# Performance work log

Hardware: AMD Instinct MI355X
Metric: run time of the kernel (lower is better)

## Reference

```python
import math
import jax, jax.numpy as jnp
from jax import lax

D_MODEL = 1024
BATCH = 2
SEQ = 16384
DEPTH = 2

N_A_LAYERS = DEPTH // 2
N_B_LAYERS = DEPTH - N_A_LAYERS
MEM_TOKENS = 256
D_FF = 2816
HEAD_DIM = 64
MEM_HEADS = 4
MEM_WIDTH = MEM_HEADS * HEAD_DIM
MLSTM_HEADS = 4
MLSTM_HEAD_DIM = 192
MLSTM_WIDTH = MLSTM_HEADS * MLSTM_HEAD_DIM
MLSTM_CHUNK = 128
CONV_WIDTH = 4
DILATED_GROUPS = ((128, 1), (512, 4), (2048, 16))
HEADS_PER_GROUP = 4
N_DIL_HEADS = HEADS_PER_GROUP * len(DILATED_GROUPS)
DIL_WIDTH = N_DIL_HEADS * HEAD_DIM
A_IN_WIDTH = 4 * MLSTM_WIDTH + 2 * MLSTM_HEADS + MEM_WIDTH
B_IN_WIDTH = DIL_WIDTH + MEM_WIDTH
NUM_BUCKETS = 32
MAX_DISTANCE = 2048
RMS_EPS = 1e-6
NEG_INF = -1e30
ATTN_SCALE = HEAD_DIM ** -0.5


def rms_norm(x, gain):
    xf = x.astype(jnp.float32)
    y = xf * lax.rsqrt(jnp.mean(xf * xf, axis=-1, keepdims=True) + RMS_EPS)
    return (y * gain.astype(jnp.float32)).astype(x.dtype)


def swiglu(h, w_gate, w_up, w_down):
    return (jax.nn.silu(h @ w_gate) * (h @ w_up)) @ w_down


def causal_conv(x, w):
    C = x.shape[-1]
    return lax.conv_general_dilated(x, w[:, None, :].astype(x.dtype), window_strides=(1,),
                                    padding=[(w.shape[0] - 1, 0)],
                                    dimension_numbers=('NWC', 'WIO', 'NWC'),
                                    feature_group_count=C)


def t5_causal_bucket(dist):
    max_exact = NUM_BUCKETS // 2
    d_f = jnp.maximum(dist, 1).astype(jnp.float32)
    large = max_exact + (jnp.log(d_f / max_exact) / math.log(MAX_DISTANCE / max_exact)
                         * (NUM_BUCKETS - max_exact)).astype(jnp.int32)
    large = jnp.minimum(large, NUM_BUCKETS - 1)
    return jnp.where(dist < max_exact, dist, large)


def mlstm_chunkwise(q, k, v, i_pre, f_pre):
    B, S, H, DK = q.shape
    DV = v.shape[-1]
    L = MLSTM_CHUNK
    NC = S // L
    f32 = jnp.float32

    def chunks(t):
        t = t.astype(f32).reshape(B, NC, L, H, *t.shape[3:])
        return jnp.moveaxis(t, 3, 2)

    qc = chunks(q)
    kc = chunks(k) * (DK ** -0.5)
    vc = chunks(v)
    ic = chunks(i_pre)
    logf = jax.nn.log_sigmoid(chunks(f_pre))
    b = jnp.cumsum(logf, axis=-1)
    b_last = b[..., -1]
    a = b_last[..., None] - b + ic

    def step(carry, xs):
        C, n, m = carry
        k_j, v_j, a_j, bl_j = xs
        m_new = jnp.maximum(bl_j + m, jnp.max(a_j, axis=-1))
        w = jnp.exp(a_j - m_new[..., None])
        decay = jnp.exp(bl_j + m - m_new)
        C_new = decay[..., None, None] * C + jnp.einsum('bhl,bhlk,bhlv->bhkv', w, k_j, v_j)
        n_new = decay[..., None] * n + jnp.einsum('bhl,bhlk->bhk', w, k_j)
        return (C_new, n_new, m_new), (C, n, m)

    init = (jnp.zeros((B, H, DK, DV), f32), jnp.zeros((B, H, DK), f32), jnp.zeros((B, H), f32))
    xs = (jnp.moveaxis(kc, 1, 0), jnp.moveaxis(vc, 1, 0), jnp.moveaxis(a, 1, 0), jnp.moveaxis(b_last, 1, 0))
    _, (C0, n0, m0) = lax.scan(step, init, xs)
    C0 = jnp.moveaxis(C0, 0, 1)
    n0 = jnp.moveaxis(n0, 0, 1)
    m0 = jnp.moveaxis(m0, 0, 1)

    causal = jnp.tril(jnp.ones((L, L), dtype=bool))
    Dlog = jnp.where(causal, b[..., :, None] - b[..., None, :] + ic[..., None, :], NEG_INF)
    g = b + m0[..., None]
    m_t = jnp.maximum(g, jnp.max(Dlog, axis=-1))
    W = jnp.exp(Dlog - m_t[..., None]) * jnp.einsum('bchtk,bchsk->bchts', qc, kc)
    inter = jnp.exp(g - m_t)
    num = jnp.einsum('bchts,bchsv->bchtv', W, vc) + inter[..., None] * jnp.einsum('bchtk,bchkv->bchtv', qc, C0)
    den = jnp.sum(W, axis=-1) + inter * jnp.einsum('bchtk,bchk->bcht', qc, n0)
    h = num / jnp.maximum(jnp.abs(den), jnp.exp(-m_t))[..., None]
    return jnp.moveaxis(h, 2, 3).reshape(B, S, H, DV)


def dilated_group_attention(q, k, v, bias_table, window, dilation):
    B, S, H, E = q.shape
    blk = window // dilation
    span = window
    Lp = -(-S // span) * span
    nb = Lp // span
    pad = ((0, 0), (0, Lp - S), (0, 0), (0, 0))

    def to_blocks(t):
        t = jnp.pad(t.astype(jnp.float32), pad).reshape(B, Lp // dilation, dilation, H, E)
        return jnp.transpose(t, (0, 2, 1, 3, 4)).reshape(B, dilation, nb, blk, H, E)

    qb = to_blocks(q)
    kb = to_blocks(k)
    vb = to_blocks(v)
    prev = lambda t: jnp.pad(t, ((0, 0), (0, 0), (1, 0), (0, 0), (0, 0), (0, 0)))[:, :, :-1]
    kk = jnp.concatenate([prev(kb), kb], axis=3)
    vv = jnp.concatenate([prev(vb), vb], axis=3)

    qi = jnp.arange(blk)[:, None]
    kj = jnp.arange(2 * blk)[None, :]
    m_off = qi + blk - kj
    band = (m_off >= 0) & (m_off <= blk)
    bucket = t5_causal_bucket(jnp.clip(m_off, 0, blk) * dilation)
    bias = jnp.transpose(bias_table.astype(jnp.float32)[bucket], (2, 0, 1))
    n_idx = jnp.arange(nb)[:, None, None]
    allowed = band[None] & ~((n_idx == 0) & (kj[None] < blk))

    s = jnp.einsum('brnqhe,brnkhe->brnhqk', qb, kk) * ATTN_SCALE + bias
    s = jnp.where(allowed[:, None], s, NEG_INF)
    mx = jnp.max(s, axis=-1, keepdims=True)
    p = jnp.exp(s - mx)
    den = jnp.sum(p, axis=-1)
    out = jnp.einsum('brnhqk,brnkhe->brnqhe', p, vv) / jnp.moveaxis(den, 3, 4)[..., None]
    lse = mx[..., 0] + jnp.log(den)

    out = jnp.transpose(out.reshape(B, dilation, Lp // dilation, H, E), (0, 2, 1, 3, 4)).reshape(B, Lp, H, E)[:, :S]
    lse = jnp.moveaxis(lse, 3, 4).reshape(B, dilation, Lp // dilation, H)
    lse = jnp.transpose(lse, (0, 2, 1, 3)).reshape(B, Lp, H)[:, :S]
    return out, lse


def memory_cross_attention(q_mem, mem_n, w_mem_kv, q_gain, k_gain):
    B, S, _ = q_mem.shape
    M = mem_n.shape[1]
    q = rms_norm(q_mem.reshape(B, S, MEM_HEADS, HEAD_DIM), q_gain)
    kv = mem_n @ w_mem_kv
    k = rms_norm(kv[..., :MEM_WIDTH].reshape(B, M, MEM_HEADS, HEAD_DIM), k_gain)
    v = kv[..., MEM_WIDTH:].reshape(B, M, MEM_HEADS, HEAD_DIM)
    s = jnp.einsum('bshe,bmhe->bhsm', q.astype(jnp.float32), k.astype(jnp.float32)) * ATTN_SCALE
    p = jax.nn.softmax(s, axis=-1)
    out = jnp.einsum('bhsm,bmhe->bshe', p, v.astype(jnp.float32))
    return out.reshape(B, S, MEM_WIDTH).astype(q_mem.dtype)


def mlstm_mixer(h, mem_n, w_in, conv_w, gate_bias, h_gain, w_out, w_mem_kv, mq_gain, mk_gain):
    B, S, _ = h.shape
    W = MLSTM_WIDTH
    p = h @ w_in
    qk = jax.nn.silu(causal_conv(p[..., :2 * W], conv_w))
    v = p[..., 2 * W:3 * W]
    o = p[..., 3 * W:4 * W]
    gates = p[..., 4 * W:4 * W + 2 * MLSTM_HEADS].astype(jnp.float32) + gate_bias.astype(jnp.float32)
    q_mem = p[..., 4 * W + 2 * MLSTM_HEADS:]
    heads = lambda t: t.reshape(B, S, MLSTM_HEADS, MLSTM_HEAD_DIM)
    cell = mlstm_chunkwise(heads(qk[..., :W]), heads(qk[..., W:]), heads(v),
                           gates[..., :MLSTM_HEADS], gates[..., MLSTM_HEADS:])
    cell = rms_norm(cell, h_gain).reshape(B, S, W)
    h_a = (jax.nn.sigmoid(o.astype(jnp.float32)) * cell).astype(h.dtype)
    h_m = memory_cross_attention(q_mem, mem_n, w_mem_kv, mq_gain, mk_gain)
    return jnp.concatenate([h_a, h_m], axis=-1) @ w_out


def dilated_mixer(h, mem_n, k_sh, v_sh, w_q, q_gain, w_out, rel_bias, w_mem_kv, mq_gain, mk_gain):
    B, S, _ = h.shape
    p = h @ w_q
    q_d = rms_norm(p[..., :DIL_WIDTH].reshape(B, S, len(DILATED_GROUPS), HEADS_PER_GROUP, HEAD_DIM), q_gain)
    outs, lses = [], []
    for g, (window, dilation) in enumerate(DILATED_GROUPS):
        table = rel_bias[:, g * HEADS_PER_GROUP:(g + 1) * HEADS_PER_GROUP]
        o_g, l_g = dilated_group_attention(q_d[:, :, g], k_sh[:, :, g], v_sh[:, :, g], table, window, dilation)
        outs.append(o_g)
        lses.append(l_g)
    outs = jnp.stack(outs, axis=2)
    alpha = jax.nn.softmax(jnp.stack(lses, axis=2), axis=2)
    h_d = (outs * alpha[..., None]).reshape(B, S, DIL_WIDTH).astype(h.dtype)
    h_m = memory_cross_attention(p[..., DIL_WIDTH:], mem_n, w_mem_kv, mq_gain, mk_gain)
    return jnp.concatenate([h_d, h_m], axis=-1) @ w_out


def setup_inputs(seed: int = 0) -> dict:
    key = jax.random.key(seed)
    ks = iter(jax.random.split(key, 40))
    nrm = lambda shape, scale: jax.random.normal(next(ks), shape, jnp.float32) * scale
    gain = lambda shape: 1.0 + nrm(shape, 0.02)
    D, F = D_MODEL, D_FF
    return {
        'x': nrm((BATCH, SEQ, D), 1.0),
        'mem': nrm((BATCH, MEM_TOKENS, D), 1.0),
        'ffn1_norm': gain((DEPTH, D)),
        'ffn1_w_gate': nrm((DEPTH, D, F), D ** -0.5),
        'ffn1_w_up': nrm((DEPTH, D, F), D ** -0.5),
        'ffn1_w_down': nrm((DEPTH, F, D), F ** -0.5),
        'ffn2_norm': gain((DEPTH, D)),
        'ffn2_w_gate': nrm((DEPTH, D, F), D ** -0.5),
        'ffn2_w_up': nrm((DEPTH, D, F), D ** -0.5),
        'ffn2_w_down': nrm((DEPTH, F, D), F ** -0.5),
        'mix_norm': gain((DEPTH, D)),
        'mem_norm': gain((DEPTH, D)),
        'w_mem_kv': nrm((DEPTH, D, 2 * MEM_WIDTH), D ** -0.5),
        'mem_q_norm': gain((DEPTH, HEAD_DIM)),
        'mem_k_norm': gain((DEPTH, HEAD_DIM)),
        'a_w_in': nrm((N_A_LAYERS, D, A_IN_WIDTH), D ** -0.5),
        'a_conv': nrm((N_A_LAYERS, CONV_WIDTH, 2 * MLSTM_WIDTH), CONV_WIDTH ** -0.5),
        'a_gate_bias': jnp.concatenate([nrm((N_A_LAYERS, MLSTM_HEADS), 0.1),
                                        3.0 + nrm((N_A_LAYERS, MLSTM_HEADS), 0.5)], axis=-1),
        'a_h_norm': gain((N_A_LAYERS, MLSTM_HEADS, MLSTM_HEAD_DIM)),
        'a_w_out': nrm((N_A_LAYERS, MLSTM_WIDTH + MEM_WIDTH, D), (MLSTM_WIDTH + MEM_WIDTH) ** -0.5),
        'b_w_q': nrm((N_B_LAYERS, D, B_IN_WIDTH), D ** -0.5),
        'b_q_norm': gain((N_B_LAYERS, HEAD_DIM)),
        'b_w_out': nrm((N_B_LAYERS, DIL_WIDTH + MEM_WIDTH, D), (DIL_WIDTH + MEM_WIDTH) ** -0.5),
        'kv_norm': gain((D,)),
        'w_kv': nrm((D, 2 * DIL_WIDTH), D ** -0.5),
        'kv_k_norm': gain((HEAD_DIM,)),
        'rel_bias': nrm((NUM_BUCKETS, N_DIL_HEADS), 0.3),
    }


def reference(x, mem, ffn1_norm, ffn1_w_gate, ffn1_w_up, ffn1_w_down,
              ffn2_norm, ffn2_w_gate, ffn2_w_up, ffn2_w_down,
              mix_norm, mem_norm, w_mem_kv, mem_q_norm, mem_k_norm,
              a_w_in, a_conv, a_gate_bias, a_h_norm, a_w_out,
              b_w_q, b_q_norm, b_w_out, kv_norm, w_kv, kv_k_norm, rel_bias):
    B, S, _ = x.shape
    n_groups = len(DILATED_GROUPS)
    k_sh = None
    v_sh = None
    for layer in range(DEPTH):
        x = x + 0.5 * swiglu(rms_norm(x, ffn1_norm[layer]), ffn1_w_gate[layer], ffn1_w_up[layer], ffn1_w_down[layer])
        h = rms_norm(x, mix_norm[layer])
        mem_n = rms_norm(mem, mem_norm[layer])
# ... rest of the reference not shown
```

## Files before the change

### kernel.hip

```cpp
#include <hip/hip_runtime.h>
#include <hip/hip_cooperative_groups.h>
#include <stdint.h>
#include <stdio.h>
namespace cg = cooperative_groups;

typedef unsigned short bf16_t;
typedef __attribute__((ext_vector_type(8))) short bf16x8;
typedef __attribute__((ext_vector_type(4))) float f32x4;
#define LAS __attribute__((address_space(3)))
#define VMWAIT() asm volatile("s_waitcnt vmcnt(0)" ::: "memory")

constexpr int kT = 32768, kS = 16384;
constexpr int NTHR = 512, NWAVE = 8;
constexpr float EPS = 1e-6f;

constexpr size_t GU_SZ = 5632ull * 1024, DN_SZ = 1024ull * 2816, KV_SZ = 1536ull * 1024, IN_SZ = 3584ull * 1024,
                 SQ_SZ = 1024ull * 1024, MKV_SZ = 512ull * 1024;
constexpr size_t W_GU0 = 0, W_GU1 = GU_SZ, W_GU2 = 2 * GU_SZ, W_KV = 3 * GU_SZ, W_GU3 = W_KV + KV_SZ,
                 W_DN0 = W_GU3 + GU_SZ, W_DN1 = W_DN0 + DN_SZ, W_DN2 = W_DN1 + DN_SZ, W_DN3 = W_DN2 + DN_SZ,
                 W_IN = W_DN3 + DN_SZ, W_AOUT = W_IN + IN_SZ, W_BQ = W_AOUT + SQ_SZ, W_BOUT = W_BQ + SQ_SZ,
                 W_MKV0 = W_BOUT + SQ_SZ, W_MKV1 = W_MKV0 + MKV_SZ, W_END = W_MKV1 + MKV_SZ;
constexpr size_t PSZ = (size_t)kT * 768 * 2;
constexpr size_t OFF_W = 0;
constexpr size_t OFF_XB = (W_END * 2 + 255) / 256 * 256;
constexpr size_t OFF_R1 = OFF_XB + (size_t)kT * 1024 * 2;
constexpr size_t OFF_R2 = OFF_R1 + 4 * PSZ;
constexpr size_t OFF_CAT = OFF_R2 + 2 * PSZ;
constexpr size_t OFF_SSQ = OFF_CAT + (size_t)kT * 1024 * 2;
constexpr size_t OFF_G = OFF_SSQ + (size_t)kT * 16 * 4;
constexpr size_t OFF_MEMB = OFF_G + (size_t)kT * 8 * 4;
constexpr size_t OFF_SSQM = OFF_MEMB + 512ull * 1024 * 2;
constexpr size_t OFF_KMEM = OFF_SSQM + 512ull * 16 * 4;
constexpr size_t OFF_VMEM = OFF_KMEM + 2ull * 512 * 256 * 2;
constexpr size_t OFF_U = OFF_VMEM + 2ull * 512 * 256 * 2;
constexpr size_t OFF_BC = OFF_U + 1024ull * 128 * 4;
constexpr size_t OFF_EW = OFF_BC + 1024ull * 128 * 4;
constexpr size_t OFF_UMAX = OFF_EW + 1024ull * 128 * 2;
constexpr size_t OFF_BL = OFF_UMAX + 4096;
constexpr size_t OFF_M0 = OFF_BL + 4096;
constexpr size_t OFF_BAR = OFF_M0 + 4096;
constexpr size_t OFF_VTOK = OFF_BAR + 16384;
constexpr size_t OFF_END = OFF_VTOK + 2ull * 512 * 256 * 2;

struct Params {
  const float *x, *mem, *ffn1_norm, *ffn1_wg, *ffn1_wu, *ffn1_wd, *ffn2_norm, *ffn2_wg, *ffn2_wu, *ffn2_wd, *mix_norm,
      *mem_norm, *w_mem_kv, *mem_q_norm, *mem_k_norm, *a_w_in, *a_conv, *a_gate_bias, *a_h_norm, *a_w_out, *b_w_q,
      *b_q_norm, *b_w_out, *kv_norm, *w_kv, *kv_k_norm, *rel_bias;
  float* out;
  char* ws;
};

__shared__ __attribute__((aligned(16))) char smem[146432];

__device__ __forceinline__ bf16_t f2bf(float f) {
  uint32_t u = __float_as_uint(f);
  u += 0x7fffu + ((u >> 16) & 1u);
  return (bf16_t)(u >> 16);
}
__device__ __forceinline__ float bf2f(bf16_t h) { return __uint_as_float(((uint32_t)h) << 16); }
__device__ __forceinline__ float bflo(uint32_t u) { return __uint_as_float(u << 16); }
__device__ __forceinline__ float bfhi(uint32_t u) { return __uint_as_float(u & 0xffff0000u); }
__device__ __forceinline__ uint32_t pack2(float a, float b) { uint32_t r; asm("v_cvt_pk_bf16_f32 %0, %1, %2" : "=v"(r) : "v"(a), "v"(b)); return r; }
__device__ __forceinline__ float dot8(uint4 a, uint4 b) {
  return bflo(a.x) * bflo(b.x) + bfhi(a.x) * bfhi(b.x) + bflo(a.y) * bflo(b.y) + bfhi(a.y) * bfhi(b.y) +
         bflo(a.z) * bflo(b.z) + bfhi(a.z) * bfhi(b.z) + bflo(a.w) * bflo(b.w) + bfhi(a.w) * bfhi(b.w);
}
__device__ __forceinline__ float wave_sum(float v) {
  for (int o = 32; o > 0; o >>= 1) v += __shfl_xor(v, o);
  return v;
}
__device__ __forceinline__ float wave_max(float v) {
  for (int o = 32; o > 0; o >>= 1) v = fmaxf(v, __shfl_xor(v, o));
  return v;
}
__device__ __forceinline__ float dpp_ror_(float v, int) { return v; }
#define DPP_ROR_ADD(v, ctrl) v += __builtin_bit_cast(float, __builtin_amdgcn_update_dpp(0, __builtin_bit_cast(int, v), ctrl, 0xf, 0xf, false))
__device__ __forceinline__ float sum16(float v) {
  DPP_ROR_ADD(v, 0x128); DPP_ROR_ADD(v, 0x124); DPP_ROR_ADD(v, 0x122); DPP_ROR_ADD(v, 0x121);
  return v;
}
#define DPP_ROR_MAX(v, ctrl) v = fmaxf(v, __builtin_bit_cast(float, __builtin_amdgcn_update_dpp(0, __builtin_bit_cast(int, v), ctrl, 0xf, 0xf, false)))
__device__ __forceinline__ float max16(float v) {
  DPP_ROR_MAX(v, 0x128); DPP_ROR_MAX(v, 0x124); DPP_ROR_MAX(v, 0x122); DPP_ROR_MAX(v, 0x121);
  return v;
}
__device__ __forceinline__ float sigmoidf_(float x) { return __builtin_amdgcn_rcpf(1.f + __expf(-x)); }

struct WJob { size_t dst; int Nd, K; };
__device__ __forceinline__ WJob wjob(int j) {
  switch (j) {
    case 0: return {W_GU0, 5632, 1024};
    case 1: return {W_GU1, 5632, 1024};
    case 2: return {W_GU2, 5632, 1024};
    case 3: return {W_GU3, 5632, 1024};
    case 4: return {W_DN0, 1024, 2816};
    case 5: return {W_DN1, 1024, 2816};
    case 6: return {W_DN2, 1024, 2816};
    case 7: return {W_DN3, 1024, 2816};
    case 8: return {W_IN, 3584, 1024};
    case 9: return {W_AOUT, 1024, 1024};
    case 10: return {W_BQ, 1024, 1024};
    case 11: return {W_BOUT, 1024, 1024};
    case 12: return {W_KV, 1536, 1024};
    case 13: return {W_MKV0, 512, 1024};
    default: return {W_MKV1, 512, 1024};
  }
}
__device__ __forceinline__ int headmap(int r256) { const int bj = r256 >> 7, hh = (r256 & 127) >> 5, i = r256 & 31; return hh * 64 + bj * 32 + i; }
__device__ __forceinline__ void wsrc(const Params& P, int j, int n, const float*& p, int& ld, const float*& gain) {
  p = nullptr; ld = 0; gain = nullptr;
  if (j < 4) {
    int layer = j >> 1, which = j & 1;
    int pn = n >> 8, r = n & 255, bj = r >> 7, col = pn * 128 + (r & 127);
    const float* wg = which ? P.ffn2_wg : P.ffn1_wg;
    const float* wu = which ? P.ffn2_wu : P.ffn1_wu;
    p = (bj ? wu : wg) + (size_t)layer * 1024 * 2816 + col;
    ld = 2816;
    gain = (which ? P.ffn2_norm : P.ffn1_norm) + layer * 1024;
  } else if (j < 8) {
    int i = j - 4, layer = i >> 1, which = i & 1;
    p = (which ? P.ffn2_wd : P.ffn1_wd) + (size_t)layer * 2816 * 1024 + n;
    ld = 1024;
  } else if (j == 8) {
    int col = -1;
    if (n < 3072) col = n; else if (n < 3328) col = 3080 + headmap(n - 3072); else if (n < 3336) col = 3072 + (n - 3328);
    if (col >= 0) { p = P.a_w_in + col; ld = 3336; }
    gain = P.mix_norm;
  } else if (j == 9) { p = P.a_w_out + n; ld = 1024; }
  else if (j == 10) { p = P.b_w_q + (n & ~255) + headmap(n & 255); ld = 1024; gain = P.mix_norm + 1024; }
  else if (j == 11) { p = P.b_w_out + n; ld = 1024; }
  else if (j == 12) { int col = (n < 768) ? ((n & ~255) + headmap(n & 255)) : n; p = P.w_kv + col; ld = 1536; gain = P.kv_norm; }
  else { int l = j - 13; int col = (n < 256) ? headmap(n) : n; p = P.w_mem_kv + (size_t)l * 1024 * 512 + col; ld = 512; gain = P.mem_norm + l * 1024; }
}

__device__ __forceinline__ void wave_convert(const Params& P, int widx, int nwv, bool early) {
  bf16_t* W = (bf16_t*)(P.ws + OFF_W);
  const int lane = threadIdx.x & 63;
  int base = 0;
  for (int j = 0; j < 15; ++j) {
    const bool is_early = (j == 0 || j == 4 || j == 8 || j >= 13);
    if (is_early != early) continue;
    WJob wj = wjob(j);
    const int tk_cnt = wj.K >> 6, ntile = (wj.Nd >> 6) * tk_cnt;
    const int first = (widx + nwv - (base % nwv)) % nwv;
    for (int t = first; t < ntile; t += nwv) {
      const int tn = t / tk_cnt, tk = t - tn * tk_cnt, n = (tn << 6) + lane, k0 = tk << 6;
      const float* sp; int ld; const float* gain;
      wsrc(P, j, n, sp, ld, gain);
      float v[64];
#pragma unroll
      for (int k = 0; k < 64; ++k) v[k] = sp ? sp[(size_t)(k0 + k) * ld] : 0.f;
      if (gain) {
#pragma unroll
        for (int k4 = 0; k4 < 16; ++k4) {
          const float4 g4 = *(const float4*)(gain + k0 + k4 * 4);
          v[k4 * 4 + 0] *= g4.x; v[k4 * 4 + 1] *= g4.y; v[k4 * 4 + 2] *= g4.z; v[k4 * 4 + 3] *= g4.w;
        }
      }
      VMWAIT();
      bf16_t* dst = W + wj.dst + (size_t)n * wj.K + k0;
#pragma unroll
      for (int k8 = 0; k8 < 8; ++k8) {
        uint4 o;
        o.x = pack2(v[k8 * 8 + 0], v[k8 * 8 + 1]); o.y = pack2(v[k8 * 8 + 2], v[k8 * 8 + 3]);
        o.z = pack2(v[k8 * 8 + 4], v[k8 * 8 + 5]); o.w = pack2(v[k8 * 8 + 6], v[k8 * 8 + 7]);
        *(uint4*)(dst + k8 * 8) = o;
      }
    }
    base += ntile;
  }
}

__device__ __forceinline__ void phase_convert(const Params& P) {
  bf16_t* W = (bf16_t*)(P.ws + OFF_W);
  float* sT = (float*)smem;
  const int tid = threadIdx.x;
  wave_convert(P, (int)(blockIdx.x * NWAVE + (threadIdx.x >> 6)), (int)(gridDim.x * NWAVE), true);
  bf16_t* xb = (bf16_t*)(P.ws + OFF_XB);
  float* ssq = (float*)(P.ws + OFF_SSQ);
  bf16_t* memb = (bf16_t*)(P.ws + OFF_MEMB);
  float* ssqm = (float*)(P.ws + OFF_SSQM);
  const int lane = tid & 63, gw = blockIdx.x * NWAVE + (tid >> 6), nw = gridDim.x * NWAVE;
  for (int row = gw; row < kT + 512; row += nw) {
    const float* src = (row < kT) ? (P.x + (size_t)row * 1024) : (P.mem + (size_t)(row - kT) * 1024);
    bf16_t* dst = (row < kT) ? (xb + (size_t)row * 1024) : (memb + (size_t)(row - kT) * 1024);
    float* sq = (row < kT) ? (ssq + (size_t)row * 16) : (ssqm + (size_t)(row - kT) * 16);
    float ss = 0.f;
#pragma unroll
    for (int i = 0; i < 4; ++i) {
      float4 v = ((const float4*)src)[lane + 64 * i];
      ss += v.x * v.x + v.y * v.y + v.z * v.z + v.w * v.w;
      uint2 o; o.x = pack2(v.x, v.y); o.y = pack2(v.z, v.w);
      ((uint2*)dst)[lane + 64 * i] = o;
    }
    ss = wave_sum(ss);
    if (lane < 16) sq[lane] = (lane == 0) ? ss : 0.f;
  }
}

constexpr int G8_BM = 256, G8_BK = 64, G8_HALF = 128, G8_HTB = G8_HALF * G8_BK * 2, G8_NXCD = 8, G8_WGM = 8;
__device__ __forceinline__ int lds_byte(int r, int c) { const int st = (r >> 4) * 2 + (c >> 5), rr = r & 15, cc = c & 31, ob = rr * 64 + cc * 2; return st * 1024 + (ob ^ (((ob >> 9) & 1) << 5)); }
__device__ __forceinline__ void stage_rc(int b, int& R, int& C) { const int st = b / 1024, sb = b % 1024, swz = sb ^ (((sb >> 9) & 1) << 5); R = (st >> 1) * 16 + swz / 64; C = (st & 1) * 32 + (swz % 64) / 2; }
__device__ __forceinline__ int perm32(int rho) { const int n = rho >> 4, i = rho & 15; return 8 * (i >> 2) + 4 * n + (i & 3); }
struct Unit { int pm, pn; };
struct StaticOrder {
// ... 588 lines not shown
            sWw[(q * 4 + j) * 136 + scol] = f2bf(w);
          }
        }
      }
      f32x4 acc[13];
#pragma unroll
      for (int nv = 0; nv < 13; ++nv) acc[nv] = (f32x4){0.f, 0.f, 0.f, 0.f};
      bf16_t* sB = (bf16_t*)(smem + 90624);
#pragma unroll 1
      for (int kp = 0; kp < 3; ++kp) {
        __syncthreads();
        for (int i = tid; i < 208 * 8; i += NTHR) {
          const int row = i >> 3, c8 = (i & 7) * 8;
          *(uint4*)(sB + row * 72 + c8) = *(const uint4*)(C0T + ((size_t)item * 208 + row) * 192 + kp * 64 + c8);
        }
        __syncthreads();
#pragma unroll
        for (int e = 0; e < 2; ++e) {
          const bf16x8 qf = *(const bf16x8*)(sQ + (t0 + r) * 200 + (kp * 2 + e) * 32 + q * 8);
#pragma unroll
          for (int nv = 0; nv < 13; ++nv)
            acc[nv] = __builtin_amdgcn_mfma_f32_16x16x32_bf16(qf, *(const bf16x8*)(sB + (nv * 16 + r) * 72 + e * 32 + q * 8), acc[nv], 0, 0, 0);
        }
      }
#pragma unroll
      for (int j = 0; j < 4; ++j) {
        const float inter = __expf(m0 - sMx[t0 + q * 4 + j]);
#pragma unroll
        for (int nv = 0; nv < 13; ++nv) acc[nv][j] *= inter;
      }
#pragma unroll 1
      for (int sp = 0; sp < 2; ++sp) {
        __syncthreads();
        for (int i = tid; i < 192 * 8; i += NTHR) {
          const int row = i >> 3, c8 = (i & 7) * 8;
          *(uint4*)(sB + row * 72 + c8) = *(const uint4*)(VT + ((size_t)item * 192 + row) * 128 + sp * 64 + c8);
        }
        __syncthreads();
        if (sp * 2 <= ks2max) {
          const uint32_t one2 = (r == 0) ? 0x3F803F80u : 0u;
          const bf16x8 onef = u4_to_frag(make_uint4(one2, one2, one2, one2));
#pragma unroll
          for (int e = 0; e < 2; ++e) {
            const bf16x8 wf = *(const bf16x8*)(sWw + r * 136 + (sp * 2 + e) * 32 + q * 8);
#pragma unroll
            for (int nv = 0; nv < 12; ++nv)
              acc[nv] = __builtin_amdgcn_mfma_f32_16x16x32_bf16(wf, *(const bf16x8*)(sB + (nv * 16 + r) * 72 + e * 32 + q * 8), acc[nv], 0, 0, 0);
            acc[12] = __builtin_amdgcn_mfma_f32_16x16x32_bf16(wf, onef, acc[12], 0, 0, 0);
          }
        }
      }
      float hg[12];
#pragma unroll
      for (int nv = 0; nv < 12; ++nv) hg[nv] = P.a_h_norm[h * 192 + nv * 16 + r];
#pragma unroll 1
      for (int j = 0; j < 4; ++j) {
        const int trow = t0 + q * 4 + j;
        const size_t tok = tok0 + trow;
        float og[12];
#pragma unroll
        for (int nv = 0; nv < 12; ++nv) og[nv] = bf2f(Po[tok * 768 + h * 192 + nv * 16 + r]);
        float accj[13];
#pragma unroll
        for (int nv = 0; nv < 13; ++nv) accj[nv] = (j == 0) ? acc[nv][0] : (j == 1) ? acc[nv][1] : (j == 2) ? acc[nv][2] : acc[nv][3];
        const float den = __shfl(accj[12], lane & 48);
        const float mt = sBt[trow] + sMx[trow];
        const float inv = 1.f / fmaxf(fabsf(den), __expf(-mt));
        float ss = 0.f;
#pragma unroll
        for (int nv = 0; nv < 12; ++nv) { accj[nv] *= inv; ss += accj[nv] * accj[nv]; }
        ss = sum16(ss);
        const float rstd = rsqrtf(ss * (1.f / 192.f) + EPS);
        VMWAIT();
#pragma unroll
        for (int nv = 0; nv < 12; ++nv)
          Cat[tok * 1024 + h * 192 + nv * 16 + r] = f2bf(accj[nv] * rstd * hg[nv] * sigmoidf_(og[nv]));
      }
    }
  }
}

__device__ __forceinline__ float t5_bias(const float* rel_bias, int dist, int head) {
  int bucket;
  if (dist < 16) bucket = dist;
  else {
    int large = 16 + (int)(logf((float)dist / 16.f) / 4.852030263919617f * 16.f);
    bucket = large < 31 ? large : 31;
  }
  return rel_bias[bucket * 12 + head];
}

__device__ __forceinline__ void memattn_mfma(const Params& P, int layer, int gw, int nw) {
  bf16_t* Cat = (bf16_t*)(P.ws + OFF_CAT);
  const bf16_t* Kmem = (const bf16_t*)(P.ws + OFF_KMEM) + (size_t)layer * 512 * 256;
  const bf16_t* VmT = (const bf16_t*)(P.ws + OFF_VMEM) + (size_t)layer * 512 * 256;
  const int lane = threadIdx.x & 63, wid = threadIdx.x >> 6, r = lane & 15, q = lane >> 4;
  bf16_t* sP = (bf16_t*)smem + wid * (16 * 264);
  if (gw < 0) return;
  for (int item = gw; item < (kT / 16) * 4; item += nw) {
    const int head = item & 3;
    const size_t tok0 = (size_t)(item >> 2) * 16;
    const int b = (int)(tok0 / kS);
    bf16_t* qbase = Cat + tok0 * 1024 + 768 + head * 64;
    const uint4 qf0 = *(const uint4*)(qbase + (size_t)r * 1024 + q * 8);
    const uint4 qf1 = *(const uint4*)(qbase + (size_t)r * 1024 + 32 + q * 8);
    const bf16_t* Kb = Kmem + (size_t)b * 256 * 256 + head * 64 + q * 8;
    f32x4 sa[16];
#pragma unroll
    for (int n = 0; n < 16; ++n) {
      const uint4 k0 = *(const uint4*)(Kb + (size_t)(n * 16 + r) * 256);
      const uint4 k1 = *(const uint4*)(Kb + (size_t)(n * 16 + r) * 256 + 32);
      sa[n] = __builtin_amdgcn_mfma_f32_16x16x32_bf16(u4_to_frag(qf0), u4_to_frag(k0), (f32x4){0.f, 0.f, 0.f, 0.f}, 0, 0, 0);
      sa[n] = __builtin_amdgcn_mfma_f32_16x16x32_bf16(u4_to_frag(qf1), u4_to_frag(k1), sa[n], 0, 0, 0);
      if ((n & 3) == 3) __builtin_amdgcn_sched_barrier(0);
    }
    float inv[4];
#pragma unroll
    for (int j = 0; j < 4; ++j) {
      float mx = sa[0][j];
#pragma unroll
      for (int n = 1; n < 16; ++n) mx = fmaxf(mx, sa[n][j]);
      mx = max16(mx);
      float sum = 0.f;
#pragma unroll
      for (int n = 0; n < 16; ++n) {
        float p = __expf(sa[n][j] - mx);
        sum += p;
        sP[(q * 4 + j) * 264 + n * 16 + r] = f2bf(p);
      }
      inv[j] = 1.f / sum16(sum);
    }
    f32x4 o[4];
#pragma unroll
    for (int ne = 0; ne < 4; ++ne) o[ne] = (f32x4){0.f, 0.f, 0.f, 0.f};
    const bf16_t* Vb = VmT + (size_t)(b * 4 + head) * 64 * 256 + q * 8;
#pragma unroll
    for (int ks = 0; ks < 8; ++ks) {
      const bf16x8 pf = *(const bf16x8*)(sP + r * 264 + ks * 32 + q * 8);
#pragma unroll
      for (int ne = 0; ne < 4; ++ne) {
        const uint4 vf = *(const uint4*)(Vb + (size_t)(ne * 16 + r) * 256 + ks * 32);
        o[ne] = __builtin_amdgcn_mfma_f32_16x16x32_bf16(pf, u4_to_frag(vf), o[ne], 0, 0, 0);
      }
      if (ks & 1) __builtin_amdgcn_sched_barrier(0);
    }
    VMWAIT();
#pragma unroll
    for (int ne = 0; ne < 4; ++ne)
#pragma unroll
      for (int j = 0; j < 4; ++j) qbase[(size_t)(q * 4 + j) * 1024 + ne * 16 + r] = f2bf(o[ne][j] * inv[j]);
  }
}

__device__ __forceinline__ void dilated_slab(const Params& P, int pass, int sidx, int b, int p0, int hg, const float* sBias,
                                             float* sLse, bf16_t* sP) {
  bf16_t* Cat = (bf16_t*)(P.ws + OFF_CAT);
  const bf16_t* Ksh = (const bf16_t*)(P.ws + OFF_R2);
  const bf16_t* VshT = Ksh + (size_t)kT * 768;
  const int lane = threadIdx.x & 63, r = lane & 15, q = lane >> 4;
  const int g = sidx >> 4, i = sidx & 15, d = 1 << (2 * g), head = g * 4 + hg;
  const int r_res = (g == 0) ? 0 : (g == 1) ? (i >> 2) : i;
  const int sig0 = (g == 0) ? (p0 + 16 * i) : (g == 1) ? ((p0 >> 2) + 16 * (i & 3)) : (p0 >> 4);
  const size_t tokq = (size_t)b * kS + (size_t)(sig0 + r) * d + r_res;
  const uint4 qf0 = *(const uint4*)(Cat + tokq * 1024 + head * 64 + q * 8);
  const uint4 qf1 = *(const uint4*)(Cat + tokq * 1024 + head * 64 + 32 + q * 8);
  f32x4 sa[10];
  sa[0] = (f32x4){0.f, 0.f, 0.f, 0.f};
#pragma unroll
  for (int n = 1; n < 10; ++n) {
    int sigk = sig0 - 144 + n * 16 + r;
    sigk = sigk < 0 ? 0 : sigk;
    const bf16_t* kp = Ksh + ((size_t)b * kS + (size_t)sigk * d + r_res) * 768 + head * 64 + q * 8;
    const uint4 k0 = *(const uint4*)kp;
    const uint4 k1 = *(const uint4*)(kp + 32);
    sa[n] = __builtin_amdgcn_mfma_f32_16x16x32_bf16(u4_to_frag(qf0), u4_to_frag(k0), (f32x4){0.f, 0.f, 0.f, 0.f}, 0, 0, 0);
    sa[n] = __builtin_amdgcn_mfma_f32_16x16x32_bf16(u4_to_frag(qf1), u4_to_frag(k1), sa[n], 0, 0, 0);
  }
  float scl[4];
#pragma unroll
  for (int j = 0; j < 4; ++j) {
    float mx = -1e30f;
#pragma unroll
    for (int n = 1; n < 10; ++n) {
      const int mo = 144 + q * 4 + j - n * 16 - r;
      const int sigk = sig0 - 144 + n * 16 + r;
      const bool ok = (mo >= 0) && (mo <= 128) && (sigk >= 0);
      const float sv = ok ? (sa[n][j] + sBias[g * 132 + (ok ? mo : 0)]) : -1e30f;
      sa[n][j] = sv;
      mx = fmaxf(mx, sv);
    }
    mx = max16(mx);
    float sum = 0.f;
#pragma unroll
    for (int n = 1; n < 10; ++n) {
      const float p = (sa[n][j] > -1e29f) ? __expf(sa[n][j] - mx) : 0.f;
      sa[n][j] = p;
      sum += p;
    }
    sum = sum16(sum);
    const float lse = mx + __logf(sum);
    const int pw = (sig0 + q * 4 + j) * d + r_res - p0;
    if (pass == 0) {
      if (r == 0) sLse[g * 256 + pw] = lse;
      scl[j] = 0.f;
    } else {
      const float l0 = sLse[pw], l1 = sLse[256 + pw], l2 = sLse[512 + pw];
      const float L = fmaxf(fmaxf(l0, l1), l2);
      const float den = __expf(l0 - L) + __expf(l1 - L) + __expf(l2 - L);
      scl[j] = __expf(lse - L) / (den * sum);
    }
  }
  if (pass == 0) return;
#pragma unroll
  for (int j = 0; j < 4; ++j) {
#pragma unroll
    for (int n = 0; n < 10; ++n) sP[(q * 4 + j) * 168 + n * 16 + r] = f2bf(sa[n][j]);
  }
  f32x4 o[4];
#pragma unroll
  for (int ne = 0; ne < 4; ++ne) o[ne] = (f32x4){0.f, 0.f, 0.f, 0.f};
  const bf16_t* Vb = VshT + ((size_t)(b * 12 + head) * 64 + r) * kS + (size_t)r_res * (kS / d);
#pragma unroll
  for (int ks = 0; ks < 5; ++ks) {
    const bf16x8 pf = *(const bf16x8*)(sP + r * 168 + ks * 32 + q * 8);
    int sk0 = sig0 - 144 + ks * 32 + q * 8;
    sk0 = sk0 < 0 ? 0 : sk0;
#pragma unroll
    for (int ne = 0; ne < 4; ++ne) {
      const uint4 vf = *(const uint4*)(Vb + (size_t)ne * 16 * kS + sk0);
      o[ne] = __builtin_amdgcn_mfma_f32_16x16x32_bf16(pf, u4_to_frag(vf), o[ne], 0, 0, 0);
    }
  }
  VMWAIT();
#pragma unroll
  for (int ne = 0; ne < 4; ++ne)
#pragma unroll
    for (int j = 0; j < 4; ++j) {
      const size_t tok = (size_t)b * kS + (size_t)(sig0 + q * 4 + j) * d + r_res;
      Cat[tok * 1024 + head * 64 + ne * 16 + r] = f2bf(o[ne][j] * scl[j]);
    }
}

__device__ __forceinline__ void phase_dilated_mfma(const Params& P) {
  float* sBias = (float*)smem;
  float* sLse = (float*)(smem + 1584);
  const int tid = threadIdx.x, wid = tid >> 6;
  bf16_t* sP = (bf16_t*)(smem + 4656) + wid * (16 * 168);
  for (int item = blockIdx.x; item < 512; item += gridDim.x) {
    const int hg = item & 3, win = item >> 2, b = win >> 6, p0 = (win & 63) * 256;
    __syncthreads();
    for (int i = tid; i < 3 * 129; i += NTHR) {
      const int g = i / 129, mo = i - g * 129;
      sBias[g * 132 + mo] = t5_bias(P.rel_bias, mo << (2 * g), g * 4 + hg);
    }
    __syncthreads();
#pragma unroll 1
    for (int pass = 0; pass < 2; ++pass) {
#pragma unroll 1
      for (int sidx = wid; sidx < 48; sidx += NWAVE) dilated_slab(P, pass, sidx, b, p0, hg, sBias, sLse, sP);
      VMWAIT();
      __syncthreads();
    }
  }
}

#define XB_TMO      128
#define XB_XCNT(j)  (256  + 64 * (j))
#define XB_XSUB(j)  (1280 + 64 * (j))
#define XB_XGEN(j)  (2304 + 64 * (j))
#define XB_TOP      3328
#define XB_TOPGEN   3392
#define XCD_BAR_WORDS 3456
#define XB_SPIN_CAP (1u << 23)
__device__ __forceinline__ unsigned xb_ld(unsigned* p) { return __hip_atomic_load(p, __ATOMIC_RELAXED, __HIP_MEMORY_SCOPE_AGENT); }
__device__ __forceinline__ unsigned xb_add(unsigned* p, unsigned v) { return __hip_atomic_fetch_add(p, v, __ATOMIC_RELAXED, __HIP_MEMORY_SCOPE_AGENT); }
__device__ __forceinline__ unsigned xb_xcc_id() { return (unsigned)__builtin_amdgcn_s_getreg((3 << 11) | 20) & 0xFu; }
#define XB_SPIN(cond, bar) do { unsigned _sp = 0; while (cond) { __builtin_amdgcn_s_sleep(1); \
    if ((++_sp & 255u) == 0u) { if (xb_ld(&(bar)[XB_TMO])) break; if (_sp > XB_SPIN_CAP) { atomicAdd(&(bar)[XB_TMO], 1u); break; } } } } while (0)
struct XcdBarrier { unsigned* bar; unsigned x; volatile LAS unsigned* st; };
__device__ __forceinline__ XcdBarrier xcd_barrier_post(unsigned* bar, volatile LAS unsigned* st) {
  XcdBarrier b; b.bar = bar; b.x = xb_xcc_id(); b.st = st;
  if (threadIdx.x == 0) (void)xb_add(&bar[XB_XCNT(b.x)], 1u);
  return b;
}
__device__ __forceinline__ void xcd_barrier_complete(unsigned* bar, unsigned x, unsigned& nloc, unsigned& nx) {
  const unsigned Gr = gridDim.x * gridDim.y * gridDim.z;
  unsigned sum, cnt, mine, sp = 0u;
  for (;;) {
    sum = 0u; cnt = 0u; mine = 0u;
#pragma unroll
    for (unsigned j = 0; j < 16; ++j) { const unsigned c = xb_ld(&bar[XB_XCNT(j)]); sum += c; cnt += (c > 0u) ? 1u : 0u; mine = (j == x) ? c : mine; }
    if (sum == Gr) break;
    __builtin_amdgcn_s_sleep(1);
    if ((++sp & 255u) == 0u) { if (xb_ld(&bar[XB_TMO])) break; if (sp > XB_SPIN_CAP) { atomicAdd(&bar[XB_TMO], 1u); break; } }
  }
  nloc = mine > 0u ? mine : 1u; nx = cnt > 0u ? cnt : 1u;
}
__device__ __forceinline__ void xcd_barrier(const XcdBarrier& b) {
  asm volatile("s_waitcnt vmcnt(0)" ::: "memory");
  __syncthreads();
  if (threadIdx.x == 0) {
    unsigned* bar = b.bar;
    __builtin_amdgcn_s_waitcnt(0);
    unsigned nloc = b.st[0], nx = b.st[1];
    if (nloc == 0u) { xcd_barrier_complete(bar, b.x, nloc, nx); b.st[0] = nloc; b.st[1] = nx; }
    const unsigned old = xb_add(&bar[XB_XSUB(b.x)], 1u);
    const unsigned gen = old / nloc;
    if (old + 1u == (gen + 1u) * nloc) {
      __builtin_amdgcn_fence(__ATOMIC_RELEASE, "agent");
      asm volatile("s_waitcnt vmcnt(0)" ::: "memory");
      const unsigned og = xb_add(&bar[XB_TOP], 1u);
      const unsigned tg = og / nx;
      if (og + 1u == (tg + 1u) * nx) xb_add(&bar[XB_TOPGEN], 1u);
      else XB_SPIN(xb_ld(&bar[XB_TOPGEN]) == tg, bar);
      __builtin_amdgcn_fence(__ATOMIC_ACQUIRE, "agent");
      xb_add(&bar[XB_XGEN(b.x)], 1u);
      asm volatile("s_waitcnt vmcnt(0)" ::: "memory");
    } else {
      XB_SPIN(xb_ld(&bar[XB_XGEN(b.x)]) == gen, bar);
      __builtin_amdgcn_fence(__ATOMIC_ACQUIRE, "agent");
      asm volatile("s_waitcnt vmcnt(0)" ::: "memory");
    }
  }
  __syncthreads();
}
#define grid_barrier() xcd_barrier(xbar_)

constexpr int NPHASE = 17;
#ifndef ONLY_PHASE
#define ONLY_PHASE -1
#endif
#ifndef SKIP12
#define SKIP12 0
#endif
#ifndef SKIP14
#define SKIP14 0
#endif
#define PH(n) (ONLY_PHASE < 0 || ONLY_PHASE == (n))

__device__ __forceinline__ char* launder(char* p) { asm volatile("" : "+s"(p)); return p; }
__global__ void __launch_bounds__(512, 2) fwd_megakernel(Params P, int pb, int pe) {
#define W ((bf16_t*)(wsl + OFF_W))
#define xb ((bf16_t*)(wsl + OFF_XB))
#define H ((bf16_t*)(wsl + OFF_R1))
#define Pbase ((bf16_t*)(wsl + OFF_R1))
#define Ksh ((bf16_t*)(wsl + OFF_R2))
#define Vsh (Ksh + (size_t)kT * 768)
#define Cat ((bf16_t*)(wsl + OFF_CAT))
#define ssq ((float*)(wsl + OFF_SSQ))
#define G ((float*)(wsl + OFF_G))
#define memb ((bf16_t*)(wsl + OFF_MEMB))
#define ssqm ((float*)(wsl + OFF_SSQM))
#define Kmem ((bf16_t*)(wsl + OFF_KMEM))
#define Vmem ((bf16_t*)(wsl + OFF_VMEM))
  if (pe < -12345) cg::this_grid().sync();
  volatile LAS unsigned* xst_ = (volatile LAS unsigned*)(smem + 131072);
  if (threadIdx.x == 0) { xst_[0] = 0u; xst_[1] = 0u; }
  __syncthreads();
  XcdBarrier xbar_;
  xbar_.bar = (unsigned*)(P.ws + OFF_BAR); xbar_.x = 0; xbar_.st = xst_;
  if (pe - pb > 1) xbar_ = xcd_barrier_post((unsigned*)(P.ws + OFF_BAR), xst_);
  if (pb == 100) {
    char* wsl = P.ws;
    for (size_t i = (size_t)blockIdx.x * NTHR + threadIdx.x; i < (size_t)kT * 1024; i += (size_t)gridDim.x * NTHR) P.out[i] = bf2f(Cat[i]);
    return;
  }
  {
    if (pb <= 0 && 0 < pe && PH(0)) { char* wsl = launder(P.ws); Params Q = P; Q.ws = wsl; (void)Q; phase_convert(Q); }
    if (pb <= 0 && 0 + 1 < pe) grid_barrier();
    if (pb <= 1 && 1 < pe && PH(1)) { char* wsl = launder(P.ws); Params Q = P; Q.ws = wsl; (void)Q; gemm8(xb, W + W_GU0, kT, 5632, 1024, Epi8Swiglu{ssq, H}); }
    if (pb <= 1 && 1 + 1 < pe) grid_barrier();
    if (pb <= 2 && 2 < pe && PH(2)) { char* wsl = launder(P.ws); Params Q = P; Q.ws = wsl; (void)Q; { gemm8(H, W + W_DN0, kT, 1024, 2816, Epi8Resid{P.x, P.out, xb, ssq, 0.5f});
      gemm8(memb, W + W_MKV0, 512, 512, 1024, Epi8MemKv{ssqm, Kmem, (bf16_t*)(wsl + OFF_VTOK), P.mem_k_norm}, 64);
      gemm8(memb, W + W_MKV1, 512, 512, 1024, Epi8MemKv{ssqm, Kmem + 512 * 256, (bf16_t*)(wsl + OFF_VTOK) + 512 * 256, P.mem_k_norm + 64}, 192);
    } }
    if (pb <= 2 && 2 + 1 < pe) grid_barrier();
    if (pb <= 3 && 3 < pe && PH(3)) { char* wsl = launder(P.ws); Params Q = P; Q.ws = wsl; (void)Q; {
      gemm8(xb, W + W_IN, kT, 3584, 1024, Epi8InProj{ssq, Pbase, Cat, G, P.mem_q_norm, P.a_gate_bias});
    } }
    if (pb <= 3 && 3 + 1 < pe) grid_barrier();
    if (pb <= 4 && 4 < pe && PH(4)) { char* wsl = launder(P.ws); Params Q = P; Q.ws = wsl; (void)Q; { memv_transpose((const bf16_t*)(wsl + OFF_VTOK), Vmem); phase_prep(Q); } }
    if (pb <= 4 && 4 + 1 < pe) grid_barrier();
    if (pb <= 5 && 5 < pe && PH(5)) { char* wsl = launder(P.ws); Params Q = P; Q.ws = wsl; (void)Q; phase_scan(Q); { const int wv = (int)(threadIdx.x >> 6) * (int)gridDim.x + (int)blockIdx.x, tot = (int)gridDim.x * NWAVE; if (tot > 416 + 64) { memattn_mfma(Q, 0, wv - 416, tot - 416); if (wv >= 416) wave_convert(Q, wv - 416, tot - 416, false); } else { memattn_mfma(Q, 0, wv, tot); wave_convert(Q, wv, tot, false); } } }
    if (pb <= 5 && 5 + 1 < pe) grid_barrier();
    if (pb <= 6 && 6 < pe && PH(6)) { char* wsl = launder(P.ws); Params Q = P; Q.ws = wsl; (void)Q; phase_chunk(Q); }
    if (pb <= 6 && 6 + 1 < pe) grid_barrier();
    if (pb <= 7 && 7 < pe && PH(7)) { char* wsl = launder(P.ws); Params Q = P; Q.ws = wsl; (void)Q; gemm8(Cat, W + W_AOUT, kT, 1024, 1024, Epi8Resid{P.out, P.out, xb, ssq, 1.f}); }
    if (pb <= 7 && 7 + 1 < pe) grid_barrier();
    if (pb <= 8 && 8 < pe && PH(8)) { char* wsl = launder(P.ws); Params Q = P; Q.ws = wsl; (void)Q; gemm8(xb, W + W_GU1, kT, 5632, 1024, Epi8Swiglu{ssq, H}); }
    if (pb <= 8 && 8 + 1 < pe) grid_barrier();
    if (pb <= 9 && 9 < pe && PH(9)) { char* wsl = launder(P.ws); Params Q = P; Q.ws = wsl; (void)Q; gemm8(H, W + W_DN1, kT, 1024, 2816, Epi8Resid{P.out, P.out, xb, ssq, 0.5f}); }
    if (pb <= 9 && 9 + 1 < pe) grid_barrier();
    if (pb <= 10 && 10 < pe && PH(10)) { char* wsl = launder(P.ws); Params Q = P; Q.ws = wsl; (void)Q; gemm8(xb, W + W_GU2, kT, 7168, 1024, Epi8KvFfn{ssq, H, Ksh, Cat, P.kv_k_norm}); }
    if (pb <= 10 && 10 + 1 < pe) grid_barrier();
    if (pb <= 11 && 11 < pe && PH(11)) { char* wsl = launder(P.ws); Params Q = P; Q.ws = wsl; (void)Q; { gemm8(H, W + W_DN2, kT, 1024, 2816, Epi8Resid{P.out, P.out, xb, ssq, 0.5f}); phase_vtranspose(Cat, Vsh); } }
    if (pb <= 11 && 11 + 1 < pe) grid_barrier();
    if (pb <= 12 && 12 < pe && PH(12) && !SKIP12) { char* wsl = launder(P.ws); Params Q = P; Q.ws = wsl; (void)Q; gemm8(xb, W + W_BQ, kT, 1024, 1024, Epi8QProj{ssq, Cat, P.b_q_norm, P.mem_q_norm + 64}); }
    if (pb <= 12 && 12 + 1 < pe) grid_barrier();
    if (pb <= 13 && 13 < pe && PH(13)) { char* wsl = launder(P.ws); Params Q = P; Q.ws = wsl; (void)Q; { phase_dilated_mfma(Q); memattn_mfma(Q, 1, (int)blockIdx.x * NWAVE + (int)(threadIdx.x >> 6), (int)gridDim.x * NWAVE); } }
    if (pb <= 13 && 13 + 1 < pe) grid_barrier();
    if (pb <= 14 && 14 < pe && PH(14) && !SKIP14) { char* wsl = launder(P.ws); Params Q = P; Q.ws = wsl; (void)Q; gemm8(Cat, W + W_BOUT, kT, 1024, 1024, Epi8Resid{P.out, P.out, xb, ssq, 1.f}); }
    if (pb <= 14 && 14 + 1 < pe) grid_barrier();
    if (pb <= 15 && 15 < pe && PH(15)) { char* wsl = launder(P.ws); Params Q = P; Q.ws = wsl; (void)Q; gemm8(xb, W + W_GU3, kT, 5632, 1024, Epi8Swiglu{ssq, H}); }
    if (pb <= 15 && 15 + 1 < pe) grid_barrier();
    if (pb <= 16 && 16 < pe && PH(16)) { char* wsl = launder(P.ws); Params Q = P; Q.ws = wsl; (void)Q; gemm8(H, W + W_DN3, kT, 1024, 2816, Epi8Resid{P.out, P.out, nullptr, ssq, 0.5f}); }
  }
}
#undef W
#undef xb
#undef H
#undef Pbase
#undef Ksh
#undef Vsh
#undef Cat
#undef ssq
#undef G
#undef memb
#undef ssqm
#undef Kmem
#undef Vmem

extern "C" void kernel_launch(void* const* d_in, const int* in_sizes, int n_in, void* d_out, int out_size, void* d_ws,
                              size_t ws_size, hipStream_t stream) {
  (void)in_sizes; (void)n_in; (void)out_size;
  static int grid_blocks = 0;
  if (!grid_blocks) {
    int dev = 0, cus = 0, per_cu = 0;
    hipGetDevice(&dev);
    hipDeviceGetAttribute(&cus, hipDeviceAttributeMultiprocessorCount, dev);
    hipOccupancyMaxActiveBlocksPerMultiprocessor(&per_cu, fwd_megakernel, NTHR, 0);
    if (per_cu > 1) per_cu = 1;
    grid_blocks = cus * per_cu;
    if (ws_size < OFF_END) fprintf(stderr, "workspace too small: %zu < %zu\n", ws_size, (size_t)OFF_END);
  }
  Params p{};
  const float** pf = (const float**)&p;
  for (int i = 0; i < 27; ++i) pf[i] = (const float*)d_in[i];
  p.out = (float*)d_out;
  p.ws = (char*)d_ws;
#ifndef RUN_PE
#define RUN_PE NPHASE
#endif
#ifdef MULTI_LAUNCH
  hipError_t e = hipSuccess;
  for (int ph = 0; ph < RUN_PE; ++ph) {
    int pb = ph, pe = ph + 1;
    hipLaunchKernelGGL(fwd_megakernel, dim3(grid_blocks), dim3(NTHR), 0, stream, p, pb, pe);
  }
#else
  hipMemsetAsync((char*)d_ws + OFF_BAR, 0, 16384, stream);
  int pb = 0, pe = RUN_PE;
  void* args[] = {&p, &pb, &pe};
  hipError_t e = hipLaunchCooperativeKernel((void*)fwd_megakernel, dim3(grid_blocks), dim3(NTHR), args, 0, stream);
#endif
  if (e != hipSuccess) fprintf(stderr, "cooperative launch failed: %s (grid %d)\n", hipGetErrorString(e), grid_blocks);
}
```

Measured before the change: 3.855 ms.

## Stage memory K/V in LDS per block for memory cross-attention and reschedule phases

Adds a block-level memory cross-attention routine that assigns each block a fixed (batch, head) pair and loads that pair's 256 memory keys and transposed values into shared memory once, then loops over token tiles reading K/V from LDS rather than global memory. The layer-0 memory attention moves from the scan phase to the prep phase, and the value transpose moves earlier into the input-projection phase so its result is ready in time. This targets repeated global K/V reads and rebalances work across phases. The trade-off is a larger shared-memory footprint, a relocated barrier-state slot, and a dependence on the grid size being a multiple of eight.

```diff
diff --git a/kernel.hip b/kernel.hip
--- a/kernel.hip
+++ b/kernel.hip
@@ -50,7 +50,7 @@
   char* ws;
 };
 
-__shared__ __attribute__((aligned(16))) char smem[146432];
+__shared__ __attribute__((aligned(16))) char smem[146448];
 
 __device__ __forceinline__ bf16_t f2bf(float f) {
   uint32_t u = __float_as_uint(f);
@@ -945,6 +945,71 @@
   }
 }
 
+__device__ __forceinline__ void memattn_block(const Params& P, int layer) {
+  bf16_t* Cat = (bf16_t*)(P.ws + OFF_CAT);
+  const bf16_t* Kmem = (const bf16_t*)(P.ws + OFF_KMEM) + (size_t)layer * 512 * 256;
+  const bf16_t* VmT = (const bf16_t*)(P.ws + OFF_VMEM) + (size_t)layer * 512 * 256;
+  const int tid = threadIdx.x, lane = tid & 63, wid = tid >> 6, r = lane & 15, q = lane >> 4;
+  bf16_t* sK = (bf16_t*)smem;
+  bf16_t* sV = (bf16_t*)(smem + 36864);
+  bf16_t* sP = (bf16_t*)(smem + 70656) + wid * (16 * 264);
+  const int combo = blockIdx.x & 7, b = combo >> 2, head = combo & 3;
+  const int rank = blockIdx.x >> 3, nrank = gridDim.x >> 3;
+  __syncthreads();
+  for (int i = tid; i < 256 * 8; i += NTHR) {
+    const int m = i >> 3, c8 = (i & 7) * 8;
+    *(uint4*)(sK + m * 72 + c8) = *(const uint4*)(Kmem + ((size_t)b * 256 + m) * 256 + head * 64 + c8);
+  }
+  for (int i = tid; i < 64 * 32; i += NTHR) {
+    const int e = i >> 5, c8 = (i & 31) * 8;
+    *(uint4*)(sV + e * 264 + c8) = *(const uint4*)(VmT + ((size_t)(b * 4 + head) * 64 + e) * 256 + c8);
+  }
+  __syncthreads();
+  for (int ts = rank * NWAVE + wid; ts < kS / 16; ts += nrank * NWAVE) {
+    const size_t tok0 = (size_t)b * kS + (size_t)ts * 16;
+    bf16_t* qbase = Cat + tok0 * 1024 + 768 + head * 64;
+    const uint4 qf0 = *(const uint4*)(qbase + (size_t)r * 1024 + q * 8);
+    const uint4 qf1 = *(const uint4*)(qbase + (size_t)r * 1024 + 32 + q * 8);
+    f32x4 sa[16];
+#pragma unroll
+    for (int n = 0; n < 16; ++n) {
+      sa[n] = __builtin_amdgcn_mfma_f32_16x16x32_bf16(u4_to_frag(qf0), *(const bf16x8*)(sK + (n * 16 + r) * 72 + q * 8), (f32x4){0.f, 0.f, 0.f, 0.f}, 0, 0, 0);
+      sa[n] = __builtin_amdgcn_mfma_f32_16x16x32_bf16(u4_to_frag(qf1), *(const bf16x8*)(sK + (n * 16 + r) * 72 + 32 + q * 8), sa[n], 0, 0, 0);
+    }
+    float inv[4];
+#pragma unroll
+    for (int j = 0; j < 4; ++j) {
+      float mx = sa[0][j];
+#pragma unroll
+      for (int n = 1; n < 16; ++n) mx = fmaxf(mx, sa[n][j]);
+      mx = max16(mx);
+      float sum = 0.f;
+#pragma unroll
+      for (int n = 0; n < 16; ++n) {
+        float p = __expf(sa[n][j] - mx);
+        sum += p;
+        sP[(q * 4 + j) * 264 + n * 16 + r] = f2bf(p);
+      }
+      inv[j] = __builtin_amdgcn_rcpf(sum16(sum));
+    }
+    f32x4 o[4];
+#pragma unroll
+    for (int ne = 0; ne < 4; ++ne) o[ne] = (f32x4){0.f, 0.f, 0.f, 0.f};
+#pragma unroll
+    for (int ks = 0; ks < 8; ++ks) {
+      const bf16x8 pf = *(const bf16x8*)(sP + r * 264 + ks * 32 + q * 8);
+#pragma unroll
+      for (int ne = 0; ne < 4; ++ne)
+        o[ne] = __builtin_amdgcn_mfma_f32_16x16x32_bf16(pf, *(const bf16x8*)(sV + (ne * 16 + r) * 264 + ks * 32 + q * 8), o[ne], 0, 0, 0);
+    }
+    VMWAIT();
+#pragma unroll
+    for (int ne = 0; ne < 4; ++ne)
+#pragma unroll
+      for (int j = 0; j < 4; ++j) qbase[(size_t)(q * 4 + j) * 1024 + ne * 16 + r] = f2bf(o[ne][j] * inv[j]);
+  }
+}
+
 __device__ __forceinline__ void dilated_slab(const Params& P, int pass, int sidx, int b, int p0, int hg, const float* sBias,
                                              float* sLse, bf16_t* sP) {
   bf16_t* Cat = (bf16_t*)(P.ws + OFF_CAT);
@@ -1147,7 +1212,7 @@
 #define Kmem ((bf16_t*)(wsl + OFF_KMEM))
 #define Vmem ((bf16_t*)(wsl + OFF_VMEM))
   if (pe < -12345) cg::this_grid().sync();
-  volatile LAS unsigned* xst_ = (volatile LAS unsigned*)(smem + 131072);
+  volatile LAS unsigned* xst_ = (volatile LAS unsigned*)(smem + 146432);
   if (threadIdx.x == 0) { xst_[0] = 0u; xst_[1] = 0u; }
   __syncthreads();
   XcdBarrier xbar_;
@@ -1170,11 +1235,12 @@
     if (pb <= 2 && 2 + 1 < pe) grid_barrier();
     if (pb <= 3 && 3 < pe && PH(3)) { char* wsl = launder(P.ws); Params Q = P; Q.ws = wsl; (void)Q; {
       gemm8(xb, W + W_IN, kT, 3584, 1024, Epi8InProj{ssq, Pbase, Cat, G, P.mem_q_norm, P.a_gate_bias});
+      memv_transpose((const bf16_t*)(wsl + OFF_VTOK), Vmem);
     } }
     if (pb <= 3 && 3 + 1 < pe) grid_barrier();
-    if (pb <= 4 && 4 < pe && PH(4)) { char* wsl = launder(P.ws); Params Q = P; Q.ws = wsl; (void)Q; { memv_transpose((const bf16_t*)(wsl + OFF_VTOK), Vmem); phase_prep(Q); } }
+    if (pb <= 4 && 4 < pe && PH(4)) { char* wsl = launder(P.ws); Params Q = P; Q.ws = wsl; (void)Q; { phase_prep(Q); if ((gridDim.x & 7) == 0) memattn_block(Q, 0); } }
     if (pb <= 4 && 4 + 1 < pe) grid_barrier();
-    if (pb <= 5 && 5 < pe && PH(5)) { char* wsl = launder(P.ws); Params Q = P; Q.ws = wsl; (void)Q; phase_scan(Q); { const int wv = (int)(threadIdx.x >> 6) * (int)gridDim.x + (int)blockIdx.x, tot = (int)gridDim.x * NWAVE; if (tot > 416 + 64) { memattn_mfma(Q, 0, wv - 416, tot - 416); if (wv >= 416) wave_convert(Q, wv - 416, tot - 416, false); } else { memattn_mfma(Q, 0, wv, tot); wave_convert(Q, wv, tot, false); } } }
+    if (pb <= 5 && 5 < pe && PH(5)) { char* wsl = launder(P.ws); Params Q = P; Q.ws = wsl; (void)Q; phase_scan(Q); { const int wv = (int)(threadIdx.x >> 6) * (int)gridDim.x + (int)blockIdx.x, tot = (int)gridDim.x * NWAVE; if (tot > 416 + 64) { if ((gridDim.x & 7) != 0) memattn_mfma(Q, 0, wv - 416, tot - 416); if (wv >= 416) wave_convert(Q, wv - 416, tot - 416, false); } else { if ((gridDim.x & 7) != 0) memattn_mfma(Q, 0, wv, tot); wave_convert(Q, wv, tot, false); } } }
     if (pb <= 5 && 5 + 1 < pe) grid_barrier();
     if (pb <= 6 && 6 < pe && PH(6)) { char* wsl = launder(P.ws); Params Q = P; Q.ws = wsl; (void)Q; phase_chunk(Q); }
     if (pb <= 6 && 6 + 1 < pe) grid_barrier();
@@ -1190,7 +1256,7 @@
     if (pb <= 11 && 11 + 1 < pe) grid_barrier();
     if (pb <= 12 && 12 < pe && PH(12) && !SKIP12) { char* wsl = launder(P.ws); Params Q = P; Q.ws = wsl; (void)Q; gemm8(xb, W + W_BQ, kT, 1024, 1024, Epi8QProj{ssq, Cat, P.b_q_norm, P.mem_q_norm + 64}); }
     if (pb <= 12 && 12 + 1 < pe) grid_barrier();
-    if (pb <= 13 && 13 < pe && PH(13)) { char* wsl = launder(P.ws); Params Q = P; Q.ws = wsl; (void)Q; { phase_dilated_mfma(Q); memattn_mfma(Q, 1, (int)blockIdx.x * NWAVE + (int)(threadIdx.x >> 6), (int)gridDim.x * NWAVE); } }
+    if (pb <= 13 && 13 < pe && PH(13)) { char* wsl = launder(P.ws); Params Q = P; Q.ws = wsl; (void)Q; { phase_dilated_mfma(Q); if ((gridDim.x & 7) == 0) memattn_block(Q, 1); else memattn_mfma(Q, 1, (int)blockIdx.x * NWAVE + (int)(threadIdx.x >> 6), (int)gridDim.x * NWAVE); } }
     if (pb <= 13 && 13 + 1 < pe) grid_barrier();
     if (pb <= 14 && 14 < pe && PH(14) && !SKIP14) { char* wsl = launder(P.ws); Params Q = P; Q.ws = wsl; (void)Q; gemm8(Cat, W + W_BOUT, kT, 1024, 1024, Epi8Resid{P.out, P.out, xb, ssq, 1.f}); }
     if (pb <= 14 && 14 + 1 < pe) grid_barrier();
```

Measured after the change: 3.789 ms. Within noise of the previous version (-1.7%).
